# Performance work log

Hardware: AMD Instinct MI355X
Metric: run time of the kernel (lower is better)

Reference implementation:

```python
import jax, jax.numpy as jnp
from jax import lax

D_MODEL = 2048
BATCH = 4
SEQ = 2048
DEPTH = 4
DEC_BATCH = 16
DEC_SEQ = 64
PAST_LEN = 4096


CONV_DIM = D_MODEL // 4
CONV_WIDTH = 31
POOL_DIM = D_MODEL // 4
POOL_WINDOWS = (2, 4, 8, 16)
POOL_GROUPS = len(POOL_WINDOWS)
POOL_GROUP_DIM = POOL_DIM // POOL_GROUPS
POOL_MAX = max(POOL_WINDOWS)
RWKV_DIM = D_MODEL // 2
HEAD_SIZE = 64
RWKV_HEADS = RWKV_DIM // HEAD_SIZE
DECAY_LORA = 64
AAA_LORA = 64
GATE_LORA = 64
RWKV_PROJ = 3 * RWKV_DIM + DECAY_LORA + AAA_LORA + GATE_LORA
MIX_DIM = CONV_DIM + POOL_DIM + RWKV_DIM
IN_PROJ = 2 * CONV_DIM + POOL_DIM + RWKV_PROJ
D_FF = -(-(8 * D_MODEL) // (3 * 256)) * 256

RMS_EPS = 1e-6
LN_EPS = 1e-5
GN_EPS = 64e-5


def rms_norm(x, g):
    xf = x.astype(jnp.float32)
    y = xf * lax.rsqrt(jnp.mean(xf * xf, axis=-1, keepdims=True) + RMS_EPS)
    return (y * g.astype(jnp.float32)).astype(x.dtype)


def conv_mixer(z, hist, conv_w, conv_b, ln_g, ln_b):
    val, gate = jnp.split(z, 2, axis=-1)
    u = val * jax.nn.sigmoid(gate)
    u_pad = jnp.concatenate([hist.astype(u.dtype), u], axis=1)
    h = lax.conv_general_dilated(u_pad, conv_w[:, None, :].astype(u.dtype), window_strides=(1,),
                                 padding='VALID', dimension_numbers=('NWC', 'WIO', 'NWC'),
                                 feature_group_count=CONV_DIM) + conv_b
    hf = h.astype(jnp.float32)
    mu = jnp.mean(hf, axis=-1, keepdims=True)
    var = jnp.mean(jnp.square(hf - mu), axis=-1, keepdims=True)
    hn = (hf - mu) * lax.rsqrt(var + LN_EPS) * ln_g.astype(jnp.float32) + ln_b.astype(jnp.float32)
    out = jax.nn.silu(hn).astype(z.dtype)
    return out, u_pad[:, -(CONV_WIDTH - 1):]


def pool_mixer(p, hist, start_pos, pool_w, pool_scale):
    B, L, _ = p.shape
    p_pad = jnp.concatenate([hist.astype(p.dtype), p], axis=1)
    pf = p_pad.astype(jnp.float32)
    csum = jnp.concatenate([jnp.zeros_like(pf[:, :1]), jnp.cumsum(pf, axis=1)], axis=1)
    end = csum[:, POOL_MAX:]
    pos = start_pos + jnp.arange(L)
    means = []
    for gi, w in enumerate(POOL_WINDOWS):
        sl = slice(gi * POOL_GROUP_DIM, (gi + 1) * POOL_GROUP_DIM)
        begin = csum[:, POOL_MAX - w:POOL_MAX - w + L, sl]
        cnt = jnp.minimum(w, pos + 1).astype(jnp.float32)[None, :, None]
        means.append((end[..., sl] - begin) / cnt)
    d = (jnp.concatenate(means, axis=-1) - pf[:, POOL_MAX - 1:]).astype(p.dtype)
    d = jnp.einsum('blgc,gcd->blgd', d.reshape(B, L, POOL_GROUPS, POOL_GROUP_DIM), pool_w)
    out = d.reshape(B, L, POOL_DIM) * pool_scale
    return out, p_pad[:, -(POOL_MAX - 1):]


def rwkv_mixer(q, shift_prev, wkv_state, mu, w0, w_up, a0, a_up, g_up, k_k, k_a, r_k, gn_g, gn_b):
    B, L, _ = q.shape
    H, N = RWKV_HEADS, HEAD_SIZE
    f32 = jnp.float32
    q_prev = jnp.concatenate([shift_prev.astype(q.dtype), q[:, :-1]], axis=1)
    qs = q + (q_prev - q) * mu
    c0 = 3 * RWKV_DIM
    r, k, v, w_lo, a_lo, g_lo = jnp.split(
        qs, [RWKV_DIM, 2 * RWKV_DIM, c0, c0 + DECAY_LORA, c0 + DECAY_LORA + AAA_LORA], axis=-1)
    w = -jax.nn.softplus(-(w0 + jnp.tanh(w_lo) @ w_up).astype(f32)) - 0.5
    decay = jnp.exp(-jnp.exp(w))
    a = jax.nn.sigmoid((a0 + a_lo @ a_up).astype(f32))
    g = jax.nn.sigmoid(g_lo) @ g_up
    hd = lambda t: t.astype(f32).reshape(B, L, H, N)
    r, k, v, decay, a = hd(r), hd(k), hd(v), hd(decay), hd(a)
    kk = k * k_k.astype(f32).reshape(H, N)
    kk = kk * lax.rsqrt(jnp.maximum(jnp.sum(kk * kk, axis=-1, keepdims=True), 1e-24))
    k = k * (1.0 + (a - 1.0) * k_a.astype(f32).reshape(H, N))

    def step(S, inp):
        r_t, w_t, k_t, v_t, kk_t, a_t = inp
        sa = jnp.einsum('bhij,bhj->bhi', S, -kk_t)
        S = (S * w_t[:, :, None, :] + sa[..., None] * (kk_t * a_t)[:, :, None, :]
             + v_t[..., None] * k_t[:, :, None, :])
        return S, jnp.einsum('bhij,bhj->bhi', S, r_t)

    xs = tuple(jnp.moveaxis(t, 1, 0) for t in (r, decay, k, v, kk, a))
    S_final, y = lax.scan(step, wkv_state.astype(f32), xs)
    y = jnp.moveaxis(y, 0, 1)
    ym = jnp.mean(y, axis=-1, keepdims=True)
    yv = jnp.mean(jnp.square(y - ym), axis=-1, keepdims=True)
    yn = (y - ym) * lax.rsqrt(yv + GN_EPS) * gn_g.astype(f32).reshape(H, N) + gn_b.astype(f32).reshape(H, N)
    bonus = jnp.sum(r * k * r_k.astype(f32), axis=-1, keepdims=True) * v
    out = (yn + bonus).reshape(B, L, RWKV_DIM).astype(q.dtype) * g
    return out, q[:, -1:], S_final


def trunk(x, cache_conv, cache_pool, state_shift, state_wkv, start_pos,
          norm_mix, w_in, conv_w, conv_b, conv_ln_g, conv_ln_b, pool_w, pool_scale,
          shift_mu, decay_w0, decay_up, iclr_a0, iclr_up, gate_up, k_k, k_a, r_k, gn_g, gn_b,
          w_out, norm_ffn, ffn_gate, ffn_up, ffn_down, norm_final):
    conv_list, pool_list, shift_list, wkv_list = [], [], [], []
    for l in range(DEPTH):
        h = rms_norm(x, norm_mix[l])
        z = h @ w_in[l]
        z_conv, z_pool, z_rwkv = jnp.split(z, [2 * CONV_DIM, 2 * CONV_DIM + POOL_DIM], axis=-1)
        o_conv, c_new = conv_mixer(z_conv, cache_conv[l], conv_w[l], conv_b[l], conv_ln_g[l], conv_ln_b[l])
        o_pool, p_new = pool_mixer(z_pool, cache_pool[l], start_pos, pool_w[l], pool_scale[l])
        o_rwkv, s_new, S_new = rwkv_mixer(z_rwkv, state_shift[l], state_wkv[l], shift_mu[l], decay_w0[l],
                                          decay_up[l], iclr_a0[l], iclr_up[l], gate_up[l], k_k[l], k_a[l],
                                          r_k[l], gn_g[l], gn_b[l])
        x = x + jnp.concatenate([o_conv, o_pool, o_rwkv], axis=-1) @ w_out[l]
        h = rms_norm(x, norm_ffn[l])
        x = x + (jax.nn.silu(h @ ffn_gate[l]) * (h @ ffn_up[l])) @ ffn_down[l]
        conv_list.append(c_new)
        pool_list.append(p_new)
        shift_list.append(s_new)
        wkv_list.append(S_new)
    y = rms_norm(x, norm_final)
    return (y, jnp.stack(conv_list), jnp.stack(pool_list), jnp.stack(shift_list), jnp.stack(wkv_list))


def setup_inputs(seed: int = 0) -> dict:
    key = jax.random.key(seed)
    ks = iter(jax.random.split(key, 40))
    nrm = lambda shape, s: jax.random.normal(next(ks), shape, jnp.float32) * s
    uni = lambda shape, lo, hi: jax.random.uniform(next(ks), shape, jnp.float32, lo, hi)
    H, N = RWKV_HEADS, HEAD_SIZE
    return {
        'x_prompt': nrm((BATCH, SEQ, D_MODEL), 1.0),
        'x_sample': nrm((DEC_BATCH, DEC_SEQ, D_MODEL), 1.0),
        'cache_conv': nrm((DEPTH, DEC_BATCH, CONV_WIDTH - 1, CONV_DIM), 0.5),
        'cache_pool': nrm((DEPTH, DEC_BATCH, POOL_MAX - 1, POOL_DIM), 1.0),
        'state_shift': nrm((DEPTH, DEC_BATCH, 1, RWKV_PROJ), 1.0),
        'state_wkv': nrm((DEPTH, DEC_BATCH, H, N, N), 0.5),
        'norm_mix': 1.0 + nrm((DEPTH, D_MODEL), 0.05),
        'w_in': nrm((DEPTH, D_MODEL, IN_PROJ), D_MODEL ** -0.5),
        'conv_w': nrm((DEPTH, CONV_WIDTH, CONV_DIM), CONV_WIDTH ** -0.5),
        'conv_b': nrm((DEPTH, CONV_DIM), 0.02),
        'conv_ln_g': 1.0 + nrm((DEPTH, CONV_DIM), 0.05),
        'conv_ln_b': nrm((DEPTH, CONV_DIM), 0.02),
        'pool_w': nrm((DEPTH, POOL_GROUPS, POOL_GROUP_DIM, POOL_GROUP_DIM), POOL_GROUP_DIM ** -0.5),
        'pool_scale': uni((DEPTH, POOL_DIM), 0.5, 1.5),
        'shift_mu': uni((DEPTH, RWKV_PROJ), 0.0, 1.0),
        'decay_w0': uni((DEPTH, RWKV_DIM), -5.0, 1.0),
        'decay_up': nrm((DEPTH, DECAY_LORA, RWKV_DIM), 0.1),
        'iclr_a0': nrm((DEPTH, RWKV_DIM), 0.1),
        'iclr_up': nrm((DEPTH, AAA_LORA, RWKV_DIM), AAA_LORA ** -0.5),
        'gate_up': nrm((DEPTH, GATE_LORA, RWKV_DIM), GATE_LORA ** -0.5),
        'k_k': 0.85 + nrm((DEPTH, RWKV_DIM), 0.05),
        'k_a': 1.0 + nrm((DEPTH, RWKV_DIM), 0.05),
        'r_k': nrm((DEPTH, H, N), 0.1),
        'gn_g': 1.0 + nrm((DEPTH, RWKV_DIM), 0.05),
        'gn_b': nrm((DEPTH, RWKV_DIM), 0.02),
        'w_out': nrm((DEPTH, MIX_DIM, D_MODEL), MIX_DIM ** -0.5),
        'norm_ffn': 1.0 + nrm((DEPTH, D_MODEL), 0.05),
        'ffn_gate': nrm((DEPTH, D_MODEL, D_FF), D_MODEL ** -0.5),
        'ffn_up': nrm((DEPTH, D_MODEL, D_FF), D_MODEL ** -0.5),
        'ffn_down': nrm((DEPTH, D_FF, D_MODEL), D_FF ** -0.5),
        'norm_final': 1.0 + nrm((D_MODEL,), 0.05),
    }


def reference(x_prompt, x_sample, cache_conv, cache_pool, state_shift, state_wkv,
              norm_mix, w_in, conv_w, conv_b, conv_ln_g, conv_ln_b, pool_w, pool_scale,
              shift_mu, decay_w0, decay_up, iclr_a0, iclr_up, gate_up, k_k, k_a, r_k, gn_g, gn_b,
              w_out, norm_ffn, ffn_gate, ffn_up, ffn_down, norm_final):
    weights = (norm_mix, w_in, conv_w, conv_b, conv_ln_g, conv_ln_b, pool_w, pool_scale,
               shift_mu, decay_w0, decay_up, iclr_a0, iclr_up, gate_up, k_k, k_a, r_k, gn_g, gn_b,
               w_out, norm_ffn, ffn_gate, ffn_up, ffn_down, norm_final)
    bp = x_prompt.shape[0]
    dt = x_prompt.dtype
    zc = jnp.zeros((DEPTH, bp, CONV_WIDTH - 1, CONV_DIM), dt)
    zp = jnp.zeros((DEPTH, bp, POOL_MAX - 1, POOL_DIM), dt)
    zs = jnp.zeros((DEPTH, bp, 1, RWKV_PROJ), dt)
    zw = jnp.zeros((DEPTH, bp, RWKV_HEADS, HEAD_SIZE, HEAD_SIZE), jnp.float32)
    y_prompt, p_conv, p_pool, p_shift, p_wkv = trunk(x_prompt, zc, zp, zs, zw, 0, *weights)
    y_sample, s_conv, s_pool, s_shift, s_wkv = trunk(x_sample, cache_conv, cache_pool, state_shift,
                                                     state_wkv, PAST_LEN, *weights)
    return (y_prompt, y_sample, p_conv, p_pool, p_shift, p_wkv, s_conv, s_pool, s_shift, s_wkv)
```

## Files before the change

kernel.hip:

```cpp
#include <hip/hip_runtime.h>
#include <hip/hip_cooperative_groups.h>
#include <cstdio>
#include <cstdint>
namespace cg = cooperative_groups;

namespace pg8 {
#define PG8_LAS __attribute__((address_space(3)))
typedef unsigned short bf16_t;
typedef short bf16x8 __attribute__((ext_vector_type(8)));
typedef float f32x4 __attribute__((ext_vector_type(4)));
typedef unsigned u32x4 __attribute__((ext_vector_type(4)));
constexpr int BM = 256, BK = 64, HALF = 128, HTB = HALF * BK * 2  , STAGE_BYTES = 8 * HTB, NXCD = 8, WGM = 8;

__host__ __device__ __forceinline__ int lds_byte(int r, int c) { const int st = (r >> 4) * 2 + (c >> 5), rr = r & 15, cc = c & 31, ob = rr * 64 + cc * 2; return st * 1024 + (ob ^ (((ob >> 9) & 1) << 5)); }
__host__ __device__ __forceinline__ void stage_rc(int b, int& R, int& C) { const int st = b / 1024, sb = b % 1024, swz = sb ^ (((sb >> 9) & 1) << 5); R = (st >> 1) * 16 + swz / 64; C = (st & 1) * 32 + (swz % 64) / 2; }
__host__ __device__ __forceinline__ int perm32(int rho) { const int n = rho >> 4, i = rho & 15; return 8 * (i >> 2) + 4 * n + (i & 3); }

struct Unit { int pm, pn, k0, nt, part; };
struct Gemm { const bf16_t* A; const bf16_t* Bt; int M, N, K; };

struct StaticOrder {
    int nM, nN, nwg, G, c, ntfull;
    __host__ __device__ void init(int M, int N, int K, int G_, int c_) { nM = M / BM; nN = N / BM; nwg = nM * nN; G = G_; c = c_; ntfull = K / BK; }
    __host__ __device__ __forceinline__ bool next(int i, Unit& u) const {
// ... 289 lines not shown
constexpr int ZQ = 1536;
constexpr float RMS_EPS = 1e-6f, LN_EPS = 1e-5f, GN_EPS = 64e-5f;
constexpr int SCR = 384;
constexpr size_t O_Y = 0;
constexpr size_t O_CONV_P = (size_t)T * D;
constexpr size_t O_POOL_P = O_CONV_P + (size_t)DEPTH * 4 * 30 * 512;
constexpr size_t O_SHIFT_P = O_POOL_P + (size_t)DEPTH * 4 * 15 * 512;
constexpr size_t O_WKV_P = O_SHIFT_P + (size_t)DEPTH * 4 * RP;
constexpr size_t O_CONV_S = O_WKV_P + (size_t)DEPTH * 4 * NH * 4096;
constexpr size_t O_POOL_S = O_CONV_S + (size_t)DEPTH * 16 * 30 * 512;
constexpr size_t O_SHIFT_S = O_POOL_S + (size_t)DEPTH * 16 * 15 * 512;
constexpr size_t O_WKV_S = O_SHIFT_S + (size_t)DEPTH * 16 * RP;
constexpr size_t O_END = O_WKV_S + (size_t)DEPTH * 16 * NH * 4096;
constexpr size_t WS_POOLW = 131072;
constexpr size_t WS_UPS = 262144;
constexpr size_t WS_WIN = 1u << 20;
constexpr size_t WS_WOUT = WS_WIN + (size_t)NZ * D * 2;
constexpr size_t WS_WGU = WS_WOUT + (size_t)D * D * 2;
constexpr size_t WS_WDN = WS_WGU + (size_t)NGU * D * 2;
constexpr size_t WS_X = WS_WDN + (size_t)D * FF * 2;
constexpr size_t WS_XN = WS_X + (size_t)T * D * 4;
constexpr size_t WS_MIX = WS_XN + (size_t)T * D * 2;
constexpr size_t WS_Z = WS_MIX + (size_t)T * D * 2;
constexpr size_t WS_ACT = WS_Z;
constexpr size_t WS_SC = WS_Z + (size_t)T * NZ * 2;
constexpr size_t WS_PART = WS_SC + (32u << 20);
constexpr size_t WS_Y = WS_SC + (size_t)T * NH * SCR * 4;
constexpr size_t WS_G = WS_Y + (size_t)T * RD * 4;
constexpr size_t WS_RK = WS_G + (size_t)T * RD * 4;
constexpr int NC = 16, CL = 128;
constexpr size_t WS_PQ = WS_RK + (size_t)T * NH * 4;
constexpr size_t WS_S0 = WS_PQ + (size_t)64 * NC * 2 * 4096 * 4;
constexpr size_t WS_GB = WS_S0 + (size_t)64 * NC * 4096 * 4;
constexpr size_t WS_END = WS_GB + (size_t)TP * RD * 4;
static_assert(WS_ACT + (size_t)T * FF * 2 <= WS_PART && WS_PART + (size_t)8 * 1024 * D * 4 <= WS_Y, "act / partial overlays");
constexpr int LDS_BYTES = 147456;

#ifndef REP_CVTW
#define REP_CVTW 1
#endif
#ifndef REP_YP
#define REP_YP 1
#endif
#ifndef REP_G1
#define REP_G1 1
#endif
#ifndef REP_N2
#define REP_N2 1
#endif
#ifndef REP_T4
#define REP_T4 1
#endif
#ifndef REP_G3
#define REP_G3 1
#endif
#ifndef REP_PREP
#define REP_PREP 1
#endif
#ifndef REP_POOL
#define REP_POOL 1
#endif
#ifndef REP_CONV
#define REP_CONV 1
#endif
#ifndef REP_P1
#define REP_P1 1
#endif
#ifndef REP_CB
#define REP_CB 1
#endif
#ifndef REP_MIXA
#define REP_MIXA 1
#endif
#ifndef REP_SCAN
#define REP_SCAN 1
#endif
#ifndef REP_POST
#define REP_POST 1
#endif
#ifndef REP_CVT
#define REP_CVT 1
#endif
#ifdef NO_SYNC
#define GSYNC() __syncthreads()
#else
#define GSYNC() do { int w_ = wave0; asm volatile("" : "+s"(w_)); xcd_barrier(xbar, w_ * 64 + (int)__builtin_amdgcn_mbcnt_hi(~0u, __builtin_amdgcn_mbcnt_lo(~0u, (unsigned)launder_v(0)))); } while (0)
#endif
__host__ __device__ __forceinline__ size_t sc_off(int t, int h) { return ((size_t)(((t >> 2) * NH + h) * 4 + (t & 3))) * SCR; }
struct Params { const float* in[31]; float* out; unsigned char* ws; };
typedef const __attribute__((address_space(4))) Params* KP;
__device__ __forceinline__ KP kargs() { KP k = (KP)__builtin_amdgcn_kernarg_segment_ptr(); asm volatile("" : "+s"(k)); return k; }
__device__ __forceinline__ int launder_v(int v) { asm volatile("" : "+v"(v)); return v; }
#define PH_BEGIN() KP kp = kargs(); int wave_ = wave0; asm volatile("" : "+s"(wave_)); const int wave = wave_; const int lane = (int)__builtin_amdgcn_mbcnt_hi(~0u, __builtin_amdgcn_mbcnt_lo(~0u, (unsigned)launder_v(0))); const int tid = wave * 64 + lane; \
    const int nb = gridDim.x, bid = blockIdx.x, gw = bid * NWAVES + wave, ngw = nb * NWAVES; unsigned char* const ws = kp->ws; (void)lane; (void)wave; (void)gw; (void)ngw; (void)ws; (void)nb; (void)bid

__device__ __forceinline__ float wave_sum(float v) {
#pragma unroll
    for (int o = 1; o < 64; o <<= 1) v += __shfl_xor(v, o);
    return v;
}
__device__ __forceinline__ unsigned f2bf(float f) { unsigned u = __builtin_bit_cast(unsigned, f); return (u + 0x7fffu + ((u >> 16) & 1u)) >> 16; }
__device__ __forceinline__ unsigned pk2(float lo, float hi) { return f2bf(lo) | (f2bf(hi) << 16); }
__device__ __forceinline__ float bf2f(bf16 v) { return __builtin_bit_cast(float, (unsigned)v << 16); }
__device__ __forceinline__ float sigm(float x) { return 1.0f / (1.0f + __expf(-x)); }

__device__ __forceinline__ void transpose_item(const float* W, int K, int N, bf16* WT, int mode, LAS float* scr, int item, int lane) {
    const int nblk = N / 32, kb = item / nblk, nb = item % nblk, k0 = 64 * kb, n0 = 32 * nb;
    const int drow0 = (mode == 0) ? n0 : ((n0 >> 7) * 256 + (n0 & 127) + (mode == 2 ? 128 : 0));
    float wv[32];
#pragma unroll
    for (int i = 0; i < 32; ++i) { const int kk = 2 * i + (lane >> 5); wv[i] = W[(size_t)(k0 + kk) * N + n0 + (lane & 31)]; }
#pragma unroll
    for (int i = 0; i < 32; ++i) { const int kk = 2 * i + (lane >> 5); scr[kk * 33 + (lane & 31)] = wv[i]; }
    asm volatile("s_waitcnt lgkmcnt(0)" ::: "memory");
    const int c = lane & 7;
#pragma unroll
    for (int j = 0; j < 4; ++j) { const int n = (lane >> 3) + 8 * j; const LAS float* s = scr + (8 * c) * 33 + n;
        u32x4 o; o.x = pk2(s[0 * 33], s[1 * 33]); o.y = pk2(s[2 * 33], s[3 * 33]); o.z = pk2(s[4 * 33], s[5 * 33]); o.w = pk2(s[6 * 33], s[7 * 33]);
        *(u32x4*)(WT + (size_t)(drow0 + n) * K + k0 + 8 * c) = o; }
    asm volatile("s_waitcnt lgkmcnt(0)" ::: "memory");
}
__device__ __forceinline__ void convert_weights(KP kp, int l, LAS unsigned char* lds, int gw, int ngw, int wave, int lane) {
    LAS float* scr = (LAS float*)(lds + wave * 16384);
    unsigned char* ws = kp->ws;
    bf16* WIN = (bf16*)(ws + WS_WIN); bf16* WOUT = (bf16*)(ws + WS_WOUT); bf16* WGU = (bf16*)(ws + WS_WGU); bf16* WDN = (bf16*)(ws + WS_WDN);
    constexpr int I_IN = (D / 64) * (NIN / 32), I_OUT = (D / 64) * (D / 32), I_G = (D / 64) * (FF / 32), I_D = (FF / 64) * (D / 32);
    constexpr int I_P = 4 * 8, I_U = 3 * 32;
    constexpr int NITEMS = I_IN + I_OUT + 2 * I_G + I_D + I_P + I_U;
    for (int it = gw; it < NITEMS; it += ngw) {
        int r = it;
        if (r < I_IN) { transpose_item(kp->in[7] + (size_t)l * D * NIN, D, NIN, WIN, 0, scr, r, lane); continue; } r -= I_IN;
        if (r < I_OUT) { transpose_item(kp->in[25] + (size_t)l * D * D, D, D, WOUT, 0, scr, r, lane); continue; } r -= I_OUT;
        if (r < I_G) { transpose_item(kp->in[27] + (size_t)l * D * FF, D, FF, WGU, 1, scr, r, lane); continue; } r -= I_G;
        if (r < I_G) { transpose_item(kp->in[28] + (size_t)l * D * FF, D, FF, WGU, 2, scr, r, lane); continue; } r -= I_G;
        if (r < I_D) { transpose_item(kp->in[29] + (size_t)l * FF * D, FF, D, WDN, 0, scr, r, lane); continue; } r -= I_D;
        if (r < I_P) { const int g = r >> 3; transpose_item(kp->in[12] + (size_t)((l * 4 + g) * 128) * 128, 128, 128, (bf16*)(ws + WS_POOLW) + (size_t)g * 128 * 128, 0, scr, r & 7, lane); continue; } r -= I_P;
        { const int m = r >> 5; const float* src = (m == 0 ? kp->in[16] : (m == 1 ? kp->in[18] : kp->in[19])) + (size_t)l * 64 * RD;
          transpose_item(src, 64, RD, (bf16*)(ws + WS_UPS) + (size_t)m * RD * 64, 0, scr, r & 31, lane); }
    }
    { const unsigned z = (unsigned)launder_v(0); for (int e = gw * 64 + lane; e < 16384; e += ngw * 64) ((u32x4*)(WIN + (size_t)NIN * D))[e] = (u32x4){z, z, z, z}; }
}
__device__ __forceinline__ void norm_rows(const float* sa, const float* sb, const float* g, float* xcopy, bf16* xn, float* fout, const float* part, int gw, int ngw, int lane) {
    for (int m = gw; m < T; m += ngw) {
        const float* row = (m < TP) ? sa + (size_t)m * D : sb + (size_t)(m - TP) * D;
        f32x4 v[8]; float ss = 0.f;
#pragma unroll
        for (int j = 0; j < 8; ++j) v[j] = ((const f32x4*)row)[lane + 64 * j];
        if (part && m >= TP) {
#pragma unroll
            for (int k = 0; k < 8; ++k)
#pragma unroll
                for (int j = 0; j < 8; ++j) v[j] += ((const f32x4*)(part + ((size_t)k * 1024 + (m - TP)) * D))[lane + 64 * j];
#pragma unroll
            for (int j = 0; j < 8; ++j) ((f32x4*)(const_cast<float*>(sb) + (size_t)(m - TP) * D))[lane + 64 * j] = v[j];
        }
#pragma unroll
        for (int j = 0; j < 8; ++j) ss += (v[j].x * v[j].x + v[j].y * v[j].y) + (v[j].z * v[j].z + v[j].w * v[j].w);
        const float rinv = 1.0f / sqrtf(wave_sum(ss) * (1.0f / D) + RMS_EPS);
// ... 24 lines not shown
#pragma unroll
    for (int i = 0; i < 32; ++i) acc[i] = bias;
    const bool first = (tau0 == 0), lastit = (tau0 + 32 == Ls);
    float* oc = prompt ? kp->out + O_CONV_P + (size_t)((l * 4 + s) * 30) * 512 : kp->out + O_CONV_S + (size_t)((l * 16 + s) * 30) * 512;
    const float* cc = kp->in[2] + (size_t)((l * 16 + s) * 30) * 512;
#pragma unroll
    for (int hf = 0; hf < 2; ++hf) {
        float pv[31], pg[31];
#pragma unroll
        for (int k = 0; k < 31; ++k) { const int ii = hf * 31 + k;
            if (ii < 30 && first) { pv[k] = prompt ? 0.f : cc[ii * 512 + c]; pg[k] = 0.f; }
            else { const bf16* zr = Z + (size_t)(t0 + ii - 30) * NZ; pv[k] = bf2f(zr[c]); pg[k] = bf2f(zr[512 + c]); } }
#pragma unroll
        for (int k = 0; k < 31; ++k) { const int ii = hf * 31 + k;
            const float u = (ii < 30 && first) ? pv[k] : pv[k] * sigm(pg[k]);
            if (ii >= 32 && lastit) oc[(ii - 32) * 512 + c] = u;
#pragma unroll
            for (int oi = 0; oi < 32; ++oi) { const int j = ii - oi; if (j >= 0 && j <= 30) acc[oi] += w[j] * u; }
        }
    }
#pragma unroll
    for (int oi = 0; oi < 32; ++oi) lds[oi * 512 + c] = acc[oi];
    __syncthreads();
    const int wave = tid >> 6, lane = tid & 63;
    const f32x4 g0 = *(const f32x4*)(kp->in[10] + l * 512 + lane * 8), g1 = *(const f32x4*)(kp->in[10] + l * 512 + lane * 8 + 4);
    const f32x4 b0 = *(const f32x4*)(kp->in[11] + l * 512 + lane * 8), b1 = *(const f32x4*)(kp->in[11] + l * 512 + lane * 8 + 4);
#pragma unroll
    for (int q = 0; q < 4; ++q) {
        const int oi = wave * 4 + q;
        f32x4 a = *(const LAS f32x4*)(lds + oi * 512 + lane * 8), b = *(const LAS f32x4*)(lds + oi * 512 + lane * 8 + 4);
        const float mean = wave_sum((a.x + a.y) + (a.z + a.w) + (b.x + b.y) + (b.z + b.w)) * (1.0f / 512.0f);
        a = a - mean; b = b - mean;
        const float var = wave_sum((a.x * a.x + a.y * a.y) + (a.z * a.z + a.w * a.w) + (b.x * b.x + b.y * b.y) + (b.z * b.z + b.w * b.w)) * (1.0f / 512.0f);
        const float rstd = 1.0f / sqrtf(var + LN_EPS);
        a = a * rstd * g0 + b0; b = b * rstd * g1 + b1;
        float o[8] = {a.x, a.y, a.z, a.w, b.x, b.y, b.z, b.w};
#pragma unroll
        for (int k = 0; k < 8; ++k) o[k] = o[k] * sigm(o[k]);
        u32x4 wv; wv.x = pk2(o[0], o[1]); wv.y = pk2(o[2], o[3]); wv.z = pk2(o[4], o[5]); wv.w = pk2(o[6], o[7]);
        *(u32x4*)(MIX + (size_t)(t0 + oi) * D + lane * 8) = wv;
    }
    __syncthreads();
}
__device__ __forceinline__ void pool_item(KP kp, int l, int item, LAS unsigned char* ldsb, int tid_in) {
    const int tid = launder_v(tid_in);
    const bf16* Z = (const bf16*)(kp->ws + WS_Z); bf16* MIX = (bf16*)(kp->ws + WS_MIX);
    LAS float* pp = (LAS float*)ldsb;
    LAS bf16* db = (LAS bf16*)(ldsb + 47 * 512 * 4);
    const int t0 = item * 32;
    int s, tau0, Ls; bool prompt;
    if (t0 < TP) { s = t0 >> 11; tau0 = t0 & 2047; Ls = 2048; prompt = true; } else { s = (t0 - TP) >> 6; tau0 = (t0 - TP) & 63; Ls = 64; prompt = false; }
    const int c = tid;
    const bool first = (tau0 == 0), lastit = (tau0 + 32 == Ls);
    float* op = prompt ? kp->out + O_POOL_P + (size_t)((l * 4 + s) * 15) * 512 : kp->out + O_POOL_S + (size_t)((l * 16 + s) * 15) * 512;
    const float* cp = kp->in[3] + (size_t)((l * 16 + s) * 15) * 512;
    {
        float pvl[47];
#pragma unroll
        for (int ii = 0; ii < 47; ++ii) {
            if (ii < 15 && first) pvl[ii] = prompt ? 0.f : cp[ii * 512 + c];
            else pvl[ii] = bf2f(Z[(size_t)(t0 + ii - 15) * NZ + 1024 + c]);
        }
#pragma unroll
        for (int ii = 0; ii < 47; ++ii) {
            pp[ii * 512 + c] = pvl[ii];
            if (ii >= 32 && lastit) op[(ii - 32) * 512 + c] = pvl[ii];
        }
    }
    const int gi = c >> 7, w = 2 << gi;
    for (int oi = 0; oi < 32; ++oi) {
        float sum = 0.f;
        for (int k = 0; k < w; ++k) sum += pp[(oi + 15 - k) * 512 + c];
        const int cnt = prompt ? min(w, tau0 + oi + 1) : w;
        const float d = sum / (float)cnt - pp[(oi + 15) * 512 + c];
        db[oi * 520 + c] = (bf16)f2bf(d);
    }
    __syncthreads();
    const int lane = tid & 63, wave = tid >> 6, n16 = lane & 15, q = lane >> 4, g = wave >> 1, nh = wave & 1;
    const bf16* WT = (const bf16*)(kp->ws + WS_POOLW) + (size_t)g * 128 * 128;
    bfx8 Bf[4][4];
#pragma unroll
    for (int nt = 0; nt < 4; ++nt)
#pragma unroll
        for (int ks = 0; ks < 4; ++ks) Bf[nt][ks] = *(const bfx8*)(WT + (size_t)(nh * 64 + nt * 16 + n16) * 128 + ks * 32 + q * 8);
    float scale[4];
#pragma unroll
    for (int nt = 0; nt < 4; ++nt) scale[nt] = kp->in[13][l * 512 + g * 128 + nh * 64 + nt * 16 + n16];
#pragma unroll
    for (int mt = 0; mt < 2; ++mt) {
        bfx8 Af[4];
#pragma unroll
        for (int ks = 0; ks < 4; ++ks) Af[ks] = *(const LAS bfx8*)(db + (mt * 16 + n16) * 520 + g * 128 + ks * 32 + q * 8);
        f32x4 acc[4];
#pragma unroll
        for (int nt = 0; nt < 4; ++nt) { acc[nt] = (f32x4){0.f, 0.f, 0.f, 0.f};
#pragma unroll
            for (int ks = 0; ks < 4; ++ks) acc[nt] = __builtin_amdgcn_mfma_f32_16x16x32_bf16(Af[ks], Bf[nt][ks], acc[nt], 0, 0, 0); }
#pragma unroll
        for (int nt = 0; nt < 4; ++nt)
#pragma unroll
            for (int r = 0; r < 4; ++r) MIX[(size_t)(t0 + mt * 16 + 4 * q + r) * D + 512 + g * 128 + nh * 64 + nt * 16 + n16] = (bf16)f2bf(acc[nt][r] * scale[nt]);
    }
    __syncthreads();
}
__device__ __forceinline__ float rowsum16(float v) { v += __shfl_xor(v, 1); v += __shfl_xor(v, 2); v += __shfl_xor(v, 4); v += __shfl_xor(v, 8); return v; }
__device__ __forceinline__ void prep_item(KP kp, int l, int item, LAS unsigned char* ldsb, int tid_in) {
    const int tid = launder_v(tid_in);
    const bf16* Z = (const bf16*)(kp->ws + WS_Z);
    float* SC = (float*)(kp->ws + WS_SC); float* G = (float*)(kp->ws + WS_G); float* RK = (float*)(kp->ws + WS_RK);
    const bf16* UPT = (const bf16*)(kp->ws + WS_UPS);
    LAS bf16* lo = (LAS bf16*)ldsb;
    const int t0 = item * 16;
    int s, tau0, Ls; bool prompt;
    if (t0 < TP) { s = t0 >> 11; tau0 = t0 & 2047; Ls = 2048; prompt = true; } else { s = (t0 - TP) >> 6; tau0 = (t0 - TP) & 63; Ls = 64; prompt = false; }
    const float* mu = kp->in[14] + (size_t)l * RP;
    const float* ssh = kp->in[4] + (size_t)(l * 16 + s) * RP;
    {
        float qv[6], qp[6], mq[6];
#pragma unroll
        for (int k = 0; k < 6; ++k) { const int e = tid + k * NTHR, tok = e / 192, col = e % 192, zc = 3072 + col, t = t0 + tok, tau = tau0 + tok;
            qv[k] = bf2f(Z[(size_t)t * NZ + ZQ + zc]);
            qp[k] = tau > 0 ? bf2f(Z[(size_t)(t - 1) * NZ + ZQ + zc]) : (prompt ? 0.f : ssh[zc]);
            mq[k] = mu[zc]; }
#pragma unroll
        for (int k = 0; k < 6; ++k) { const int e = tid + k * NTHR, tok = e / 192, col = e % 192;
            const float qs = qv[k] + (qp[k] - qv[k]) * mq[k];
            const float val = col < 64 ? tanhf(qs) : (col < 128 ? qs : sigm(qs));
            lo[((col >> 6) * 16 + tok) * 72 + (col & 63)] = (bf16)f2bf(val); }
    }
    __syncthreads();
    const int lane = tid & 63, wave = tid >> 6, n16 = lane & 15, q = lane >> 4;
#pragma unroll 1
    for (int hh = 0; hh < 2; ++hh) {
        const int h = wave * 2 + hh;
        f32x4 acc[3][4];
#pragma unroll
        for (int m = 0; m < 3; ++m) {
            bfx8 Af[2], Bf[4][2];
#pragma unroll
            for (int ks = 0; ks < 2; ++ks) Af[ks] = *(const LAS bfx8*)(lo + (m * 16 + n16) * 72 + ks * 32 + q * 8);
#pragma unroll
            for (int i = 0; i < 4; ++i)
#pragma unroll
                for (int ks = 0; ks < 2; ++ks) Bf[i][ks] = *(const bfx8*)(UPT + (size_t)(m * RD + h * 64 + i * 16 + n16) * 64 + ks * 32 + q * 8);
#pragma unroll
            for (int i = 0; i < 4; ++i) { acc[m][i] = (f32x4){0.f, 0.f, 0.f, 0.f};
#pragma unroll
                for (int ks = 0; ks < 2; ++ks) acc[m][i] = __builtin_amdgcn_mfma_f32_16x16x32_bf16(Af[ks], Bf[i][ks], acc[m][i], 0, 0, 0); }
        }
        float mur[4], muk[4], muv[4], w0c[4], a0c[4], kkc[4], kac[4], rkc[4], sr[4], sk[4], sv[4];
#pragma unroll
        for (int i = 0; i < 4; ++i) { const int c = h * 64 + i * 16 + n16;
            mur[i] = mu[c]; muk[i] = mu[RD + c]; muv[i] = mu[2 * RD + c];
            w0c[i] = kp->in[15][l * RD + c]; a0c[i] = kp->in[17][l * RD + c]; kkc[i] = kp->in[20][l * RD + c]; kac[i] = kp->in[21][l * RD + c]; rkc[i] = kp->in[22][l * RD + c];
            sr[i] = prompt ? 0.f : ssh[c]; sk[i] = prompt ? 0.f : ssh[RD + c]; sv[i] = prompt ? 0.f : ssh[2 * RD + c]; }
        float zc_[4][4][3], zp_[4][4][3];
#pragma unroll
        for (int r = 0; r < 4; ++r) {
            const int tok = 4 * q + r, t = t0 + tok, tau = tau0 + tok;
            const bf16* zr = Z + (size_t)t * NZ + ZQ;
#pragma unroll
            for (int i = 0; i < 4; ++i) { const int c = h * 64 + i * 16 + n16;
                zc_[r][i][0] = bf2f(zr[c]); zc_[r][i][1] = bf2f(zr[RD + c]); zc_[r][i][2] = bf2f(zr[2 * RD + c]);
                if (tau > 0) { zp_[r][i][0] = bf2f(zr[c - NZ]); zp_[r][i][1] = bf2f(zr[RD + c - NZ]); zp_[r][i][2] = bf2f(zr[2 * RD + c - NZ]); } else { zp_[r][i][0] = sr[i]; zp_[r][i][1] = sk[i]; zp_[r][i][2] = sv[i]; } }
        }
#pragma unroll
        for (int r = 0; r < 4; ++r) {
            const int tok = 4 * q + r, t = t0 + tok;
            float rv[4], kv[4], vv[4], av[4], dv[4], kk[4];
            float skk = 0.f;
#pragma unroll
            for (int i = 0; i < 4; ++i) { const int c = h * 64 + i * 16 + n16;
                float rr = zc_[r][i][0], k = zc_[r][i][1], v = zc_[r][i][2];
                rr += (zp_[r][i][0] - rr) * mur[i]; k += (zp_[r][i][1] - k) * muk[i]; v += (zp_[r][i][2] - v) * muv[i];
                const float xw = -(w0c[i] + acc[0][i][r]);
                const float sp = fmaxf(xw, 0.f) + log1pf(expf(-fabsf(xw)));
                dv[i] = expf(-expf(-sp - 0.5f));
                av[i] = sigm(a0c[i] + acc[1][i][r]);
                rv[i] = rr; kv[i] = k; vv[i] = v; kk[i] = k * kkc[i]; skk += kk[i] * kk[i];
                G[(size_t)t * RD + c] = acc[2][i][r];
                }
            skk = rowsum16(skk);
            const float rinv = 1.0f / sqrtf(fmaxf(skk, 1e-24f));
            float srk = 0.f;
#pragma unroll
            for (int i = 0; i < 4; ++i) {
                const float kkn = kk[i] * rinv, kpv = kv[i] * (1.0f + (av[i] - 1.0f) * kac[i]), bb = kkn * av[i];
                srk += rv[i] * kpv * rkc[i];
                float* sc = SC + sc_off(t, h) + i * 16 + n16;
                sc[0] = dv[i]; sc[64] = kkn; sc[128] = bb; sc[192] = kpv; sc[256] = rv[i]; sc[320] = vv[i];
            }
            srk = rowsum16(srk);
            if (n16 == 0) RK[t * NH + h] = srk;
        }
    }
    if (tau0 + 16 == Ls) {
        float* osh = prompt ? kp->out + O_SHIFT_P + (size_t)(l * 4 + s) * RP : kp->out + O_SHIFT_S + (size_t)(l * 16 + s) * RP;
        const bf16* zr = Z + (size_t)(t0 + 15) * NZ + ZQ;
        for (int e = tid; e < RP; e += NTHR) osh[e] = bf2f(zr[e]);
    }
    __syncthreads();
}

__device__ __forceinline__ void sc_issue(f32x4 (&r)[4], const LAS f32x4* o, int c) {
    if (c < 4) {
#pragma unroll
        for (int i = 0; i < 4; ++i) r[i] = o[16 + 4 * c + i];
    } else { const int j = c - 4; r[0] = o[j]; r[1] = o[32 + j]; r[2] = o[48 + j]; r[3] = o[64 + j]; }
}
template <int MODE>
__device__ __forceinline__ void scan_run(const float* SC, int tg0, int nsteps, int h, LAS float* wl  , int lane,
                                         const float* Sinit, float* Y, float* GB, float* Sout, float* PQout) {
    constexpr int GS = 4, NCH = 20;
    f32x2 S[32];
    f32x2 P[(MODE == 3) ? 32 : 1];
    if (MODE == 3) {
// ... 73 lines not shown
#pragma unroll
        for (int nt = 0; nt < 4; ++nt)
#pragma unroll
            for (int ks = 0; ks < 16; ++ks) Bv[nt][ks] = S0q[(size_t)(ks * 64 + nt * 16 + n) * 4 + kq];
    }
    float gng[4], gnb[4];
#pragma unroll
    for (int nt = 0; nt < 4; ++nt) { gng[nt] = kp->in[23][l * RD + h * 64 + nt * 16 + n]; gnb[nt] = kp->in[24][l * RD + h * 64 + nt * 16 + n]; }
#pragma unroll 1
    for (int mt = 0; mt < NMT; ++mt) {
        const int tb = tg0 + mt * 16;
        float Av[16];
        if (S0q) { const float* grow = GB + (size_t)(tb + n) * RD + h * 64 + kq;
#pragma unroll
            for (int ks = 0; ks < 16; ++ks) Av[ks] = grow[ks * 4]; }
        f32x4 acc[4]; float vv[4][4], gg[4][4], rk[4];
#pragma unroll
        for (int r = 0; r < 4; ++r) { const int t = tb + 4 * kq + r; rk[r] = RK[t * NH + h];
#pragma unroll
            for (int nt = 0; nt < 4; ++nt) { acc[nt][r] = Y[(size_t)t * RD + h * 64 + nt * 16 + n]; vv[nt][r] = SC[sc_off(t, h) + 320 + nt * 16 + n]; gg[nt][r] = G[(size_t)t * RD + h * 64 + nt * 16 + n]; } }
        if (S0q) {
#pragma unroll
            for (int ks = 0; ks < 16; ++ks)
#pragma unroll
                for (int nt = 0; nt < 4; ++nt) acc[nt] = __builtin_amdgcn_mfma_f32_16x16x4f32(Av[ks], Bv[nt][ks], acc[nt], 0, 0, 0);
        }
#pragma unroll
        for (int r = 0; r < 4; ++r) {
            const int t = tb + 4 * kq + r;
            const float mean = rowsum16((acc[0][r] + acc[1][r]) + (acc[2][r] + acc[3][r])) * (1.0f / 64.0f);
            float d[4], qq = 0.f;
#pragma unroll
            for (int nt = 0; nt < 4; ++nt) { d[nt] = acc[nt][r] - mean; qq += d[nt] * d[nt]; }
            const float rstd = 1.0f / sqrtf(rowsum16(qq) * (1.0f / 64.0f) + GN_EPS);
#pragma unroll
            for (int nt = 0; nt < 4; ++nt) { const float o = ((d[nt] * rstd * gng[nt] + gnb[nt]) + rk[r] * vv[nt][r]) * gg[nt][r];
                MIX[(size_t)t * D + 1024 + h * 64 + nt * 16 + n] = (bf16)f2bf(o); }
        }
    }
}
__device__ __forceinline__ void combine_chain(const float* PQ, float* S0, float* Sfin, LAS unsigned char* lds, int tid, int wave, int lane) {
    LAS f32x4* pl = (LAS f32x4*)lds;
    LAS f32x4* xch = (LAS f32x4*)(lds + 16384);
    f32x2 S[32];
#pragma unroll
    for (int j = 0; j < 32; ++j) S[j] = (f32x2){0.f, 0.f};
    const int n4a = 2 * wave, n4b = 2 * wave + 1;
    const f32x4* Pc = (const f32x4*)PQ;
    f32x4 p0 = Pc[tid], p1 = Pc[tid + 512];
    for (int c = 0; c < NC; ++c) {
        const f32x4* Qc = (const f32x4*)(PQ + (size_t)(c * 2 + 1) * 4096);
        pl[tid] = p0; pl[tid + 512] = p1;
        f32x4 na = Qc[n4a * 64 + lane], nb = Qc[n4b * 64 + lane];
        if (c + 1 < NC) { const f32x4* Pn = (const f32x4*)(PQ + (size_t)((c + 1) * 2) * 4096); p0 = Pn[tid]; p1 = Pn[tid + 512]; }
        __syncthreads();
        f32x2 a0 = (f32x2){na.x, na.y}, a1 = (f32x2){na.z, na.w}, b0 = (f32x2){nb.x, nb.y}, b1 = (f32x2){nb.z, nb.w};
#pragma unroll
        for (int j = 0; j < 32; ++j) {
            const f32x4 pa0 = pl[n4a * 64 + 2 * j], pb0 = pl[n4b * 64 + 2 * j], pa1 = pl[n4a * 64 + 2 * j + 1], pb1 = pl[n4b * 64 + 2 * j + 1];
            const f32x2 s0 = (f32x2){S[j].x, S[j].x}, s1 = (f32x2){S[j].y, S[j].y};
            a0 += s0 * (f32x2){pa0.x, pa0.y}; a1 += s0 * (f32x2){pa0.z, pa0.w}; b0 += s0 * (f32x2){pb0.x, pb0.y}; b1 += s0 * (f32x2){pb0.z, pb0.w};
            a0 += s1 * (f32x2){pa1.x, pa1.y}; a1 += s1 * (f32x2){pa1.z, pa1.w}; b0 += s1 * (f32x2){pb1.x, pb1.y}; b1 += s1 * (f32x2){pb1.z, pb1.w};
            if ((j & 1) == 1) __builtin_amdgcn_sched_barrier(0);
        }
        na = (f32x4){a0.x, a0.y, a1.x, a1.y}; nb = (f32x4){b0.x, b0.y, b1.x, b1.y};
        if (c + 1 < NC) {
            xch[n4a * 64 + lane] = na; xch[n4b * 64 + lane] = nb;
            f32x4* So = (f32x4*)(S0 + (size_t)(c + 1) * 4096);
            So[n4a * 64 + lane] = na; So[n4b * 64 + lane] = nb;
            __syncthreads();
#pragma unroll
            for (int j = 0; j < 16; ++j) { const f32x4 v = xch[j * 64 + lane]; S[2 * j] = (f32x2){v.x, v.y}; S[2 * j + 1] = (f32x2){v.z, v.w}; }
        } else {
            *(f32x4*)(Sfin + lane * 64 + 8 * wave) = na; *(f32x4*)(Sfin + lane * 64 + 8 * wave + 4) = nb;
        }
        __syncthreads();
    }
}
__global__ void __launch_bounds__(NTHR, 2) fwd_mega(Params p) {
    extern __shared__ __attribute__((aligned(16))) unsigned char lds_raw[];
    LAS unsigned char* lds = (LAS unsigned char*)lds_raw;
    const int wave0 = __builtin_amdgcn_readfirstlane((int)threadIdx.x >> 6);
    volatile LAS unsigned* MISC = (volatile LAS unsigned*)(lds + 131072);
    if (threadIdx.x < 16) MISC[threadIdx.x] = 0u;
    __syncthreads();
    const XcdBarrier xbar = xcd_barrier_post((unsigned*)p.ws + 4096, MISC, (int)threadIdx.x);
    cg::this_grid().sync();

#pragma unroll 1
    for (int l = 0; l < DEPTH; ++l) {
        for (int rep = 0; rep < REP_CVT; ++rep) { PH_BEGIN();
#ifndef NO_CVT
          _Pragma("unroll 1") for (int rc = 0; rc < REP_CVTW; ++rc) convert_weights(kp, l, lds, gw, ngw, wave, lane);
#endif
#ifndef NO_NORM
          float* X = (float*)(ws + WS_X); bf16* XN = (bf16*)(ws + WS_XN);
          if (l == 0) norm_rows(kp->in[0], kp->in[1], kp->in[6], X, XN, nullptr, nullptr, gw, ngw, lane);
          else norm_rows(X, X + (size_t)TP * D, kp->in[6] + l * D, nullptr, XN, nullptr, (const float*)(ws + WS_PART), gw, ngw, lane);
#endif
        }
        GSYNC();
#ifndef NO_GEMM1
        _Pragma("unroll 1") for (int rg = 0; rg < REP_G1; ++rg) { PH_BEGIN(); pg8::Gemm g{(const bf16*)(ws + WS_XN), (const bf16*)(ws + WS_WIN), T, NZ, D}; pg8::StaticOrder S; S.init(T, NZ, D, nb, bid); pg8::EpiStoreBf16 E{(bf16*)(ws + WS_Z), NZ};
          pg8::gemm_phase<pg8::EpiStoreBf16, pg8::StaticOrder, true, true>(lds, g, S, E, tid); }
#endif
        GSYNC();
        for (int rep = 0; rep < REP_MIXA; ++rep) { PH_BEGIN();
          if (rep) __syncthreads();
          for (int it = bid; it < 1152; it += nb) {
#ifndef NO_PREP
            if (it < 576) _Pragma("unroll 1") for (int r_ = 0; r_ < REP_PREP; ++r_) prep_item(kp, l, it, lds, tid);
#endif
#ifndef NO_POOL
            if (it >= 576 && it < 864) _Pragma("unroll 1") for (int r_ = 0; r_ < REP_POOL; ++r_) pool_item(kp, l, it - 576, lds, tid);
#endif
#ifndef NO_CONV
            if (it >= 864) _Pragma("unroll 1") for (int r_ = 0; r_ < REP_CONV; ++r_) conv_item(kp, l, it - 864, (LAS float*)lds, tid);
#endif
          }
        }
        GSYNC();
#ifndef NO_SCAN
        for (int rep = 0; rep < REP_SCAN; ++rep) {
        if (rep) GSYNC();
        for (int rp = 0; rp < REP_P1; ++rp) { PH_BEGIN();
            const float* SC = (const float*)(ws + WS_SC); float* Y = (float*)(ws + WS_Y); float* PQ = (float*)(ws + WS_PQ); float* GB = (float*)(ws + WS_GB);
            LAS float* wl = (LAS float*)(lds + wave * 12288);
            for (int task = wave * nb + bid; task < 64 * NC + 256; task += NWAVES * nb) {
                if (task < 64 * NC) {
                    const int ch = task / NC, c = task % NC, s = ch >> 4, h = ch & 15;
                    scan_run<3>(SC, s * 2048 + c * CL, CL, h, wl, lane, nullptr, Y, GB, nullptr, PQ + (size_t)((ch * NC + c) * 2) * 4096);
                } else {
                    const int ch = task - 64 * NC, b = ch >> 4, h = ch & 15;
                    scan_run<1>(SC, TP + b * 64, 64, h, wl, lane, kp->in[5] + (size_t)((l * 16 + b) * NH + h) * 4096, Y, nullptr, kp->out + O_WKV_S + (size_t)((l * 16 + b) * NH + h) * 4096, nullptr);
                }
            }
        }
        GSYNC();
        for (int rp = 0; rp < REP_CB; ++rp) { PH_BEGIN();
            for (int ch = bid; ch < 64; ch += nb) { const int s = ch >> 4, h = ch & 15;
                combine_chain((const float*)(ws + WS_PQ) + (size_t)ch * NC * 2 * 4096, (float*)(ws + WS_S0) + (size_t)ch * NC * 4096, kp->out + O_WKV_P + (size_t)((l * 4 + s) * NH + h) * 4096, lds, tid, wave, lane); }
        }
        GSYNC();
        _Pragma("unroll 1") for (int ry = 0; ry < REP_YP; ++ry) { PH_BEGIN();
            const float* S0 = (const float*)(ws + WS_S0);
            constexpr int UPC = CL / 64, NPU = 64 * NC * UPC;
            for (int u = wave * nb + bid; u < NPU + 256; u += NWAVES * nb) {
                if (u < NPU) { const int task = u / UPC, hf = u % UPC, ch = task / NC, c = task % NC, s = ch >> 4, h = ch & 15;
                    ypost_task<4>(kp, l, c == 0 ? nullptr : S0 + (size_t)(ch * NC + c) * 4096, s * 2048 + c * CL + hf * 64, h, lane); }
                else { const int ch = u - NPU, b = ch >> 4, h = ch & 15; ypost_task<4>(kp, l, nullptr, TP + b * 64, h, lane); }
            }
        }
        }
#endif
        GSYNC();
#ifndef NO_GEMM2
        { PH_BEGIN(); pg8::Gemm g{(const bf16*)(ws + WS_MIX), (const bf16*)(ws + WS_WOUT), T, D, D}; pg8::TailOrder S; S.init(D, D, nb, bid); pg8::EpiResAdd E{(float*)(ws + WS_X), D, (float*)(ws + WS_PART)};
          pg8::gemm_phase<pg8::EpiResAdd, pg8::TailOrder, true, true>(lds, g, S, E, tid); }
#endif
        GSYNC();
#ifndef NO_NORM
        _Pragma("unroll 1") for (int rn = 0; rn < REP_N2; ++rn) { PH_BEGIN(); float* X = (float*)(ws + WS_X); norm_rows(X, X + (size_t)TP * D, kp->in[26] + l * D, nullptr, (bf16*)(ws + WS_XN), nullptr, rn == 0 ? (const float*)(ws + WS_PART) : nullptr, gw, ngw, lane); }
#endif
        GSYNC();
#ifndef NO_GEMM3
        _Pragma("unroll 1") for (int rg = 0; rg < REP_G3; ++rg) { PH_BEGIN(); pg8::Gemm g{(const bf16*)(ws + WS_XN), (const bf16*)(ws + WS_WGU), T, NGU, D}; pg8::StaticOrder S; S.init(T, NGU, D, nb, bid); pg8::EpiSwiGLU E{(bf16*)(ws + WS_ACT), FF};
          pg8::gemm_phase<pg8::EpiSwiGLU, pg8::StaticOrder, true, true>(lds, g, S, E, tid); }
#endif
        GSYNC();
#ifndef NO_GEMM4
        _Pragma("unroll 1") for (int rt = 0; rt < REP_T4; ++rt) { PH_BEGIN(); pg8::Gemm g{(const bf16*)(ws + WS_ACT), (const bf16*)(ws + WS_WDN), T, D, FF}; pg8::TailOrder S; S.init(D, FF, nb, bid, rt); pg8::EpiResAdd E{(float*)(ws + WS_X), D, (float*)(ws + WS_PART)};
          pg8::gemm_phase<pg8::EpiResAdd, pg8::TailOrder, true, true>(lds, g, S, E, tid); }
#endif
        GSYNC();
    }
#ifndef NO_NORM
    { PH_BEGIN(); float* X = (float*)(ws + WS_X); norm_rows(X, X + (size_t)TP * D, kp->in[30], nullptr, nullptr, kp->out + O_Y, (const float*)(ws + WS_PART), gw, ngw, lane); }
#endif
}

extern "C" void kernel_launch(void* const* d_in, const int* in_sizes, int n_in, void* d_out, int out_size, void* d_ws, size_t ws_size, hipStream_t stream) {
    static int grid = 0;
    if (grid == 0) {
        if (n_in != 31 || (size_t)out_size != O_END || ws_size < WS_END) { fprintf(stderr, "kernel_launch: unexpected shapes: n_in %d out %d ws %zu (need %zu)\n", n_in, out_size, ws_size, (size_t)WS_END); grid = -1; return; }
        int dev = 0, cus = 0, per_cu = 0;
        hipGetDevice(&dev);
        hipDeviceGetAttribute(&cus, hipDeviceAttributeMultiprocessorCount, dev);
        if (hipFuncSetAttribute((const void*)fwd_mega, hipFuncAttributeMaxDynamicSharedMemorySize, LDS_BYTES) != hipSuccess) { fprintf(stderr, "kernel_launch: hipFuncSetAttribute failed\n"); grid = -1; return; }
        hipOccupancyMaxActiveBlocksPerMultiprocessor(&per_cu, (const void*)fwd_mega, NTHR, LDS_BYTES);
        (void)hipGetLastError();
        if (per_cu < 1) { fprintf(stderr, "kernel_launch: occupancy query says %d blocks per CU\n", per_cu); per_cu = 1; }
        grid = cus * 1;
    }
    if (grid < 0) return;
    Params p{};
    for (int i = 0; i < 31; ++i) p.in[i] = (const float*)d_in[i];
    p.out = (float*)d_out; p.ws = (unsigned char*)d_ws;
    if (hipMemsetAsync(d_ws, 0, 65536, stream) != hipSuccess) { fprintf(stderr, "kernel_launch: memset failed\n"); return; }
    void* args[] = {&p};
    hipError_t e = hipLaunchCooperativeKernel((const void*)fwd_mega, dim3(grid), dim3(NTHR), args, LDS_BYTES, stream);
    if (e != hipSuccess) fprintf(stderr, "cooperative launch failed: %s (grid %d)\n", hipGetErrorString(e), grid);
}
```

Measured before the change: 5.944 ms.

## Double-buffer converted weights and overlap next-layer conversion with the scan phase

Adds a second bf16 weight workspace and alternates layers between the two buffers. Only layer 0 converts its weights up front; each later layer's fp32-to-bf16 transpose runs on waves 5+ during the previous layer's WKV scan phase, hiding the conversion behind less busy work. It also swaps several math routines for hardware approximations (rcp, rsq, fast exp/log, tanh via exp) and replaces the shuffle-based wave reductions with ds_swizzle/bpermute. The cost is a larger workspace, extra LDS pressure and load imbalance in the scan phase, and slightly less accurate transcendental results.

```diff
diff --git a/kernel.hip b/kernel.hip
--- a/kernel.hip
+++ b/kernel.hip
@@ -345,7 +345,9 @@
 constexpr size_t WS_PQ = WS_RK + (size_t)T * NH * 4;
 constexpr size_t WS_S0 = WS_PQ + (size_t)64 * NC * 2 * 4096 * 4;
 constexpr size_t WS_GB = WS_S0 + (size_t)64 * NC * 4096 * 4;
-constexpr size_t WS_END = WS_GB + (size_t)TP * RD * 4;
+constexpr size_t WS_W2 = WS_GB + (size_t)TP * RD * 4;
+constexpr size_t WSET = WS_X - WS_WIN;
+constexpr size_t WS_END = WS_W2 + WSET;
 static_assert(WS_ACT + (size_t)T * FF * 2 <= WS_PART && WS_PART + (size_t)8 * 1024 * D * 4 <= WS_Y, "act / partial overlays");
 constexpr int LDS_BYTES = 147456;
 
@@ -407,15 +409,18 @@
 #define PH_BEGIN() KP kp = kargs(); int wave_ = wave0; asm volatile("" : "+s"(wave_)); const int wave = wave_; const int lane = (int)__builtin_amdgcn_mbcnt_hi(~0u, __builtin_amdgcn_mbcnt_lo(~0u, (unsigned)launder_v(0))); const int tid = wave * 64 + lane; \
     const int nb = gridDim.x, bid = blockIdx.x, gw = bid * NWAVES + wave, ngw = nb * NWAVES; unsigned char* const ws = kp->ws; (void)lane; (void)wave; (void)gw; (void)ngw; (void)ws; (void)nb; (void)bid
 
+template <int M> __device__ __forceinline__ float swz_xor(float v) { return __builtin_bit_cast(float, __builtin_amdgcn_ds_swizzle(__builtin_bit_cast(int, v), 0x1f | (M << 10))); }
+__device__ __forceinline__ float rowsum16(float v) { v += swz_xor<1>(v); v += swz_xor<2>(v); v += swz_xor<4>(v); v += swz_xor<8>(v); return v; }
 __device__ __forceinline__ float wave_sum(float v) {
-#pragma unroll
-    for (int o = 1; o < 64; o <<= 1) v += __shfl_xor(v, o);
+    v = rowsum16(v); v += swz_xor<16>(v);
+    const int ln = (int)__builtin_amdgcn_mbcnt_hi(~0u, __builtin_amdgcn_mbcnt_lo(~0u, (unsigned)launder_v(0)));
+    v += __builtin_bit_cast(float, __builtin_amdgcn_ds_bpermute((ln ^ 32) << 2, __builtin_bit_cast(int, v)));
     return v;
 }
 __device__ __forceinline__ unsigned f2bf(float f) { unsigned u = __builtin_bit_cast(unsigned, f); return (u + 0x7fffu + ((u >> 16) & 1u)) >> 16; }
 __device__ __forceinline__ unsigned pk2(float lo, float hi) { return f2bf(lo) | (f2bf(hi) << 16); }
 __device__ __forceinline__ float bf2f(bf16 v) { return __builtin_bit_cast(float, (unsigned)v << 16); }
-__device__ __forceinline__ float sigm(float x) { return 1.0f / (1.0f + __expf(-x)); }
+__device__ __forceinline__ float sigm(float x) { return __builtin_amdgcn_rcpf(1.0f + __expf(-x)); }
 
 __device__ __forceinline__ void transpose_item(const float* W, int K, int N, bf16* WT, int mode, LAS float* scr, int item, int lane) {
     const int nblk = N / 32, kb = item / nblk, nb = item % nblk, k0 = 64 * kb, n0 = 32 * nb;
@@ -433,10 +438,10 @@
         *(u32x4*)(WT + (size_t)(drow0 + n) * K + k0 + 8 * c) = o; }
     asm volatile("s_waitcnt lgkmcnt(0)" ::: "memory");
 }
-__device__ __forceinline__ void convert_weights(KP kp, int l, LAS unsigned char* lds, int gw, int ngw, int wave, int lane) {
-    LAS float* scr = (LAS float*)(lds + wave * 16384);
+__device__ __forceinline__ void convert_weights(KP kp, int l, LAS float* scr, int gw, int ngw, int lane) {
     unsigned char* ws = kp->ws;
-    bf16* WIN = (bf16*)(ws + WS_WIN); bf16* WOUT = (bf16*)(ws + WS_WOUT); bf16* WGU = (bf16*)(ws + WS_WGU); bf16* WDN = (bf16*)(ws + WS_WDN);
+    unsigned char* wsw = kp->ws + ((l & 1) ? (WS_W2 - WS_WIN) : 0);
+    bf16* WIN = (bf16*)(wsw + WS_WIN); bf16* WOUT = (bf16*)(wsw + WS_WOUT); bf16* WGU = (bf16*)(wsw + WS_WGU); bf16* WDN = (bf16*)(wsw + WS_WDN);
     constexpr int I_IN = (D / 64) * (NIN / 32), I_OUT = (D / 64) * (D / 32), I_G = (D / 64) * (FF / 32), I_D = (FF / 64) * (D / 32);
     constexpr int I_P = 4 * 8, I_U = 3 * 32;
     constexpr int NITEMS = I_IN + I_OUT + 2 * I_G + I_D + I_P + I_U;
@@ -527,7 +532,7 @@
         const float mean = wave_sum((a.x + a.y) + (a.z + a.w) + (b.x + b.y) + (b.z + b.w)) * (1.0f / 512.0f);
         a = a - mean; b = b - mean;
         const float var = wave_sum((a.x * a.x + a.y * a.y) + (a.z * a.z + a.w * a.w) + (b.x * b.x + b.y * b.y) + (b.z * b.z + b.w * b.w)) * (1.0f / 512.0f);
-        const float rstd = 1.0f / sqrtf(var + LN_EPS);
+        const float rstd = __builtin_amdgcn_rsqf(var + LN_EPS);
         a = a * rstd * g0 + b0; b = b * rstd * g1 + b1;
         float o[8] = {a.x, a.y, a.z, a.w, b.x, b.y, b.z, b.w};
 #pragma unroll
@@ -567,7 +572,7 @@
         float sum = 0.f;
         for (int k = 0; k < w; ++k) sum += pp[(oi + 15 - k) * 512 + c];
         const int cnt = prompt ? min(w, tau0 + oi + 1) : w;
-        const float d = sum / (float)cnt - pp[(oi + 15) * 512 + c];
+        const float d = sum * __builtin_amdgcn_rcpf((float)cnt) - pp[(oi + 15) * 512 + c];
         db[oi * 520 + c] = (bf16)f2bf(d);
     }
     __syncthreads();
@@ -598,7 +603,6 @@
     }
     __syncthreads();
 }
-__device__ __forceinline__ float rowsum16(float v) { v += __shfl_xor(v, 1); v += __shfl_xor(v, 2); v += __shfl_xor(v, 4); v += __shfl_xor(v, 8); return v; }
 __device__ __forceinline__ void prep_item(KP kp, int l, int item, LAS unsigned char* ldsb, int tid_in) {
     const int tid = launder_v(tid_in);
     const bf16* Z = (const bf16*)(kp->ws + WS_Z);
@@ -620,7 +624,7 @@
 #pragma unroll
         for (int k = 0; k < 6; ++k) { const int e = tid + k * NTHR, tok = e / 192, col = e % 192;
             const float qs = qv[k] + (qp[k] - qv[k]) * mq[k];
-            const float val = col < 64 ? tanhf(qs) : (col < 128 ? qs : sigm(qs));
+            const float val = col < 64 ? (1.0f - 2.0f * __builtin_amdgcn_rcpf(1.0f + __expf(2.0f * qs))) : (col < 128 ? qs : sigm(qs));
             lo[((col >> 6) * 16 + tok) * 72 + (col & 63)] = (bf16)f2bf(val); }
     }
     __syncthreads();
@@ -669,14 +673,14 @@
                 float rr = zc_[r][i][0], k = zc_[r][i][1], v = zc_[r][i][2];
                 rr += (zp_[r][i][0] - rr) * mur[i]; k += (zp_[r][i][1] - k) * muk[i]; v += (zp_[r][i][2] - v) * muv[i];
                 const float xw = -(w0c[i] + acc[0][i][r]);
-                const float sp = fmaxf(xw, 0.f) + log1pf(expf(-fabsf(xw)));
-                dv[i] = expf(-expf(-sp - 0.5f));
+                const float sp = fmaxf(xw, 0.f) + __logf(1.0f + __expf(-fabsf(xw)));
+                dv[i] = __expf(-__expf(-sp - 0.5f));
                 av[i] = sigm(a0c[i] + acc[1][i][r]);
                 rv[i] = rr; kv[i] = k; vv[i] = v; kk[i] = k * kkc[i]; skk += kk[i] * kk[i];
                 G[(size_t)t * RD + c] = acc[2][i][r];
                 }
             skk = rowsum16(skk);
-            const float rinv = 1.0f / sqrtf(fmaxf(skk, 1e-24f));
+            const float rinv = __builtin_amdgcn_rsqf(fmaxf(skk, 1e-24f));
             float srk = 0.f;
 #pragma unroll
             for (int i = 0; i < 4; ++i) {
@@ -816,7 +820,7 @@
             float d[4], qq = 0.f;
 #pragma unroll
             for (int nt = 0; nt < 4; ++nt) { d[nt] = acc[nt][r] - mean; qq += d[nt] * d[nt]; }
-            const float rstd = 1.0f / sqrtf(rowsum16(qq) * (1.0f / 64.0f) + GN_EPS);
+            const float rstd = __builtin_amdgcn_rsqf(rowsum16(qq) * (1.0f / 64.0f) + GN_EPS);
 #pragma unroll
             for (int nt = 0; nt < 4; ++nt) { const float o = ((d[nt] * rstd * gng[nt] + gnb[nt]) + rk[r] * vv[nt][r]) * gg[nt][r];
                 MIX[(size_t)t * D + 1024 + h * 64 + nt * 16 + n] = (bf16)f2bf(o); }
@@ -875,7 +879,7 @@
     for (int l = 0; l < DEPTH; ++l) {
         for (int rep = 0; rep < REP_CVT; ++rep) { PH_BEGIN();
 #ifndef NO_CVT
-          _Pragma("unroll 1") for (int rc = 0; rc < REP_CVTW; ++rc) convert_weights(kp, l, lds, gw, ngw, wave, lane);
+          if (l == 0) convert_weights(kp, 0, (LAS float*)(lds + wave * 16384), gw, ngw, lane);
 #endif
 #ifndef NO_NORM
           float* X = (float*)(ws + WS_X); bf16* XN = (bf16*)(ws + WS_XN);
@@ -885,7 +889,7 @@
         }
         GSYNC();
 #ifndef NO_GEMM1
-        _Pragma("unroll 1") for (int rg = 0; rg < REP_G1; ++rg) { PH_BEGIN(); pg8::Gemm g{(const bf16*)(ws + WS_XN), (const bf16*)(ws + WS_WIN), T, NZ, D}; pg8::StaticOrder S; S.init(T, NZ, D, nb, bid); pg8::EpiStoreBf16 E{(bf16*)(ws + WS_Z), NZ};
+        _Pragma("unroll 1") for (int rg = 0; rg < REP_G1; ++rg) { PH_BEGIN(); pg8::Gemm g{(const bf16*)(ws + WS_XN), (const bf16*)(ws + WS_WIN + ((l & 1) ? (WS_W2 - WS_WIN) : 0)), T, NZ, D}; pg8::StaticOrder S; S.init(T, NZ, D, nb, bid); pg8::EpiStoreBf16 E{(bf16*)(ws + WS_Z), NZ};
           pg8::gemm_phase<pg8::EpiStoreBf16, pg8::StaticOrder, true, true>(lds, g, S, E, tid); }
 #endif
         GSYNC();
@@ -910,6 +914,7 @@
         for (int rp = 0; rp < REP_P1; ++rp) { PH_BEGIN();
             const float* SC = (const float*)(ws + WS_SC); float* Y = (float*)(ws + WS_Y); float* PQ = (float*)(ws + WS_PQ); float* GB = (float*)(ws + WS_GB);
             LAS float* wl = (LAS float*)(lds + wave * 12288);
+            if (wave >= 5 && l + 1 < DEPTH) convert_weights(kp, l + 1, (LAS float*)(lds + 98304 + (wave - 5) * 8448), bid * 3 + (wave - 5), nb * 3, lane);
             for (int task = wave * nb + bid; task < 64 * NC + 256; task += NWAVES * nb) {
                 if (task < 64 * NC) {
                     const int ch = task / NC, c = task % NC, s = ch >> 4, h = ch & 15;
@@ -939,7 +944,7 @@
 #endif
         GSYNC();
 #ifndef NO_GEMM2
-        { PH_BEGIN(); pg8::Gemm g{(const bf16*)(ws + WS_MIX), (const bf16*)(ws + WS_WOUT), T, D, D}; pg8::TailOrder S; S.init(D, D, nb, bid); pg8::EpiResAdd E{(float*)(ws + WS_X), D, (float*)(ws + WS_PART)};
+        { PH_BEGIN(); pg8::Gemm g{(const bf16*)(ws + WS_MIX), (const bf16*)(ws + WS_WOUT + ((l & 1) ? (WS_W2 - WS_WIN) : 0)), T, D, D}; pg8::TailOrder S; S.init(D, D, nb, bid); pg8::EpiResAdd E{(float*)(ws + WS_X), D, (float*)(ws + WS_PART)};
           pg8::gemm_phase<pg8::EpiResAdd, pg8::TailOrder, true, true>(lds, g, S, E, tid); }
 #endif
         GSYNC();
@@ -948,12 +953,12 @@
 #endif
         GSYNC();
 #ifndef NO_GEMM3
-        _Pragma("unroll 1") for (int rg = 0; rg < REP_G3; ++rg) { PH_BEGIN(); pg8::Gemm g{(const bf16*)(ws + WS_XN), (const bf16*)(ws + WS_WGU), T, NGU, D}; pg8::StaticOrder S; S.init(T, NGU, D, nb, bid); pg8::EpiSwiGLU E{(bf16*)(ws + WS_ACT), FF};
+        _Pragma("unroll 1") for (int rg = 0; rg < REP_G3; ++rg) { PH_BEGIN(); pg8::Gemm g{(const bf16*)(ws + WS_XN), (const bf16*)(ws + WS_WGU + ((l & 1) ? (WS_W2 - WS_WIN) : 0)), T, NGU, D}; pg8::StaticOrder S; S.init(T, NGU, D, nb, bid); pg8::EpiSwiGLU E{(bf16*)(ws + WS_ACT), FF};
           pg8::gemm_phase<pg8::EpiSwiGLU, pg8::StaticOrder, true, true>(lds, g, S, E, tid); }
 #endif
         GSYNC();
 #ifndef NO_GEMM4
-        _Pragma("unroll 1") for (int rt = 0; rt < REP_T4; ++rt) { PH_BEGIN(); pg8::Gemm g{(const bf16*)(ws + WS_ACT), (const bf16*)(ws + WS_WDN), T, D, FF}; pg8::TailOrder S; S.init(D, FF, nb, bid, rt); pg8::EpiResAdd E{(float*)(ws + WS_X), D, (float*)(ws + WS_PART)};
+        _Pragma("unroll 1") for (int rt = 0; rt < REP_T4; ++rt) { PH_BEGIN(); pg8::Gemm g{(const bf16*)(ws + WS_ACT), (const bf16*)(ws + WS_WDN + ((l & 1) ? (WS_W2 - WS_WIN) : 0)), T, D, FF}; pg8::TailOrder S; S.init(D, FF, nb, bid, rt); pg8::EpiResAdd E{(float*)(ws + WS_X), D, (float*)(ws + WS_PART)};
           pg8::gemm_phase<pg8::EpiResAdd, pg8::TailOrder, true, true>(lds, g, S, E, tid); }
 #endif
         GSYNC();
```

Result: faster. 5.735 ms (-3.5%).
